# Kernel tuning notes

Hardware: AMD Instinct MI355X
Metric: run time of the kernel (lower is better)

The kernel has to match this reference:

```python
import math
import jax, jax.numpy as jnp
from jax import lax

D_MODEL = 1024
BATCH = 8
SEQ = 2048
DEPTH = 1
DEC_BATCH = 128
DEC_SEQ = 4

MIX_SSM = D_MODEL // 2
MIX_CONV = D_MODEL - MIX_SSM
SSM_GROUP_CH = 16
SSM_GROUPS = MIX_SSM // SSM_GROUP_CH
SSM_STATE = 64
CONV_K = 3
N_MEM = 256
XATTN_HEADS = 4
XATTN_HEAD_DIM = D_MODEL // XATTN_HEADS
D_FF = 256 * ((8 * D_MODEL // 3 + 255) // 256)
FFN_CONV_K = 3
EPS = 1e-6


F32 = jnp.float32


def rms_norm(x, g):
    xf = x.astype(F32)
    y = xf * lax.rsqrt(jnp.mean(xf * xf, axis=-1, keepdims=True) + EPS)
    return (y * g.astype(F32)).astype(x.dtype)


def causal_dwconv(x, w, prev):
    k = w.shape[0]
    t = x.shape[1]
    xp = jnp.concatenate([prev.astype(x.dtype), x], axis=1)
    y = xp[:, 0:t] * w[0]
    for j in range(1, k):
        y = y + xp[:, j:j + t] * w[j]
    return y, xp[:, t:]


def _complex_affine_combine(e1, e2):
    ar1, ai1, br1, bi1 = e1
    ar2, ai2, br2, bi2 = e2
    return (ar2 * ar1 - ai2 * ai1,
            ar2 * ai1 + ai2 * ar1,
            ar2 * br1 - ai2 * bi1 + br2,
            ar2 * bi1 + ai2 * br1 + bi2)


def s5_ssm(u, A_re, A_im, log_dt, B_re, B_im, C_re, C_im, D, s0):
    b, t, _ = u.shape
    G, P, N = SSM_GROUPS, SSM_GROUP_CH, SSM_STATE
    uf = u.astype(F32).reshape(b, t, G, P)
    dt = jnp.exp(log_dt.astype(F32))[:, None]
    lr = A_re.astype(F32)
    li = A_im.astype(F32)
    mag = jnp.exp(dt * lr)
    ph = dt * li
    ar = mag * jnp.cos(ph)
    ai = mag * jnp.sin(ph)
    den = lr * lr + li * li
    cr = ((ar - 1.0) * lr + ai * li) / den
    ci = (ai * lr - (ar - 1.0) * li) / den
    Br = B_re.astype(F32)
    Bi = B_im.astype(F32)
    bbr = cr[..., None] * Br - ci[..., None] * Bi
    bbi = cr[..., None] * Bi + ci[..., None] * Br
    bu_r = jnp.einsum('gnp,btgp->tbgn', bbr, uf)
    bu_i = jnp.einsum('gnp,btgp->tbgn', bbi, uf)
    a_r = jnp.broadcast_to(ar[None, None], (t, 1, G, N))
    a_i = jnp.broadcast_to(ai[None, None], (t, 1, G, N))
    acum_r, acum_i, s_r, s_i = lax.associative_scan(
        _complex_affine_combine, (a_r, a_i, bu_r, bu_i), axis=0)
    if s0 is not None:
        s0r = s0[0].astype(F32)[None]
        s0i = s0[1].astype(F32)[None]
        s_r, s_i = (s_r + acum_r * s0r - acum_i * s0i,
                    s_i + acum_r * s0i + acum_i * s0r)
    y = (jnp.einsum('gpn,tbgn->btgp', C_re.astype(F32), s_r)
         - jnp.einsum('gpn,tbgn->btgp', C_im.astype(F32), s_i)
         + D.astype(F32) * uf)
    return (y.reshape(b, t, MIX_SSM).astype(u.dtype),
            s_r[-1].astype(u.dtype), s_i[-1].astype(u.dtype))


def memory_kv(mem, g, w_k, w_v):
    b = mem.shape[0]
    m = rms_norm(mem, g)
    k = (m @ w_k).reshape(b, N_MEM, XATTN_HEADS, XATTN_HEAD_DIM)
    v = (m @ w_v).reshape(b, N_MEM, XATTN_HEADS, XATTN_HEAD_DIM)
    return k, v


def cross_attention(h, k, v, w_q, w_xo):
    b, t, _ = h.shape
    q = (h @ w_q).reshape(b, t, XATTN_HEADS, XATTN_HEAD_DIM)
    s = jnp.einsum('bthd,bmhd->bhtm', q, k.astype(q.dtype)).astype(F32) * (XATTN_HEAD_DIM ** -0.5)
    pr = jax.nn.softmax(s, axis=-1).astype(h.dtype)
    o = jnp.einsum('bhtm,bmhd->bthd', pr, v.astype(h.dtype)).reshape(b, t, XATTN_HEADS * XATTN_HEAD_DIM)
    return o @ w_xo


def decoder_layer(x, mem_k, mem_v, prev, p):
    b = x.shape[0]
    if prev is None:
        s0 = None
        conv_prev = jnp.zeros((b, CONV_K - 1, MIX_CONV), x.dtype)
        ffn_prev = jnp.zeros((b, FFN_CONV_K - 1, D_FF), x.dtype)
    else:
        s0 = (prev[0], prev[1])
        conv_prev, ffn_prev = prev[2], prev[3]

    h = rms_norm(x, p['norm_mix'])
    z = h @ p['w_in']
    u, xin, bg, cg = jnp.split(z, [MIX_SSM, MIX_SSM + MIX_CONV, MIX_SSM + 2 * MIX_CONV], axis=-1)
    y_ssm, s_re, s_im = s5_ssm(u, p['ssm_A_re'], p['ssm_A_im'], p['ssm_log_dt'], p['ssm_B_re'],
                               p['ssm_B_im'], p['ssm_C_re'], p['ssm_C_im'], p['ssm_D'], s0)
    y_ssm = jax.nn.gelu(y_ssm)
    y_ssm = y_ssm * jax.nn.sigmoid(y_ssm @ p['w_glu'] + p['b_glu'])
    conv_y, conv_buf = causal_dwconv(cg * xin, p['conv_w'], conv_prev)
    y_conv = bg * conv_y
    mixed = jnp.concatenate([rms_norm(y_ssm, p['norm_ssm_out']),
                             rms_norm(y_conv, p['norm_conv_out'])], axis=-1)
    x = x + mixed @ p['w_out']

    x = x + cross_attention(rms_norm(x, p['norm_xattn']), mem_k, mem_v, p['w_q'], p['w_xo'])

    h = rms_norm(x, p['norm_ffn'])
    a, ffn_buf = causal_dwconv(h @ p['w_up'], p['ffn_conv_w'], ffn_prev)
    x = x + (jax.nn.gelu(a) * (h @ p['w_gate'])) @ p['w_down']
    return x, (s_re, s_im, conv_buf, ffn_buf)


def setup_inputs(seed: int = 0) -> dict:
    key = jax.random.key(seed)
    ks = iter(jax.random.split(key, 48))
    L, D = DEPTH, D_MODEL
    G, N, P = SSM_GROUPS, SSM_STATE, SSM_GROUP_CH

    def nrm(shape, scale):
        return scale * jax.random.normal(next(ks), shape, F32)

    def gain(shape):
        return 1.0 + nrm(shape, 0.02)

    n_idx = jnp.arange(N, dtype=F32)
    return {
        "x_prompt": nrm((BATCH, SEQ, D), 1.0),
        "x_sample": nrm((DEC_BATCH, DEC_SEQ, D), 1.0),
        "mem_prompt": nrm((BATCH, N_MEM, D), 1.0),
        "cache_mem_k": nrm((L, DEC_BATCH, N_MEM, XATTN_HEADS, XATTN_HEAD_DIM), 1.0),
        "cache_mem_v": nrm((L, DEC_BATCH, N_MEM, XATTN_HEADS, XATTN_HEAD_DIM), 1.0),
        "state_ssm_re": nrm((L, DEC_BATCH, G, N), 0.1),
        "state_ssm_im": nrm((L, DEC_BATCH, G, N), 0.1),
        "state_conv": nrm((L, DEC_BATCH, CONV_K - 1, MIX_CONV), 1.0),
        "state_ffn_conv": nrm((L, DEC_BATCH, FFN_CONV_K - 1, D_FF), 1.0),
        "norm_mix": gain((L, D)),
        "w_in": nrm((L, D, MIX_SSM + 3 * MIX_CONV), D ** -0.5),
        "ssm_A_re": -0.5 + nrm((L, G, N), 0.01),
        "ssm_A_im": math.pi * n_idx + nrm((L, G, N), 0.01),
        "ssm_log_dt": jax.random.uniform(next(ks), (L, G), F32, math.log(1e-3), math.log(1e-1)),
        "ssm_B_re": nrm((L, G, N, P), (2 * P) ** -0.5),
        "ssm_B_im": nrm((L, G, N, P), (2 * P) ** -0.5),
        "ssm_C_re": nrm((L, G, P, N), (2 * N) ** -0.5),
        "ssm_C_im": nrm((L, G, P, N), (2 * N) ** -0.5),
        "ssm_D": nrm((L, G, P), 1.0),
        "w_glu": nrm((L, MIX_SSM, MIX_SSM), MIX_SSM ** -0.5),
        "b_glu": nrm((L, MIX_SSM), 0.02),
        "conv_w": nrm((L, CONV_K, MIX_CONV), CONV_K ** -0.5),
        "norm_ssm_out": gain((L, MIX_SSM)),
        "norm_conv_out": gain((L, MIX_CONV)),
        "w_out": nrm((L, D, D), D ** -0.5),
        "norm_xattn": gain((L, D)),
        "norm_mem": gain((L, D)),
        "w_q": nrm((L, D, XATTN_HEADS * XATTN_HEAD_DIM), D ** -0.5),
        "w_k": nrm((L, D, XATTN_HEADS * XATTN_HEAD_DIM), D ** -0.5),
        "w_v": nrm((L, D, XATTN_HEADS * XATTN_HEAD_DIM), D ** -0.5),
        "w_xo": nrm((L, XATTN_HEADS * XATTN_HEAD_DIM, D), D ** -0.5),
        "norm_ffn": gain((L, D)),
        "w_up": nrm((L, D, D_FF), D ** -0.5),
        "w_gate": nrm((L, D, D_FF), D ** -0.5),
        "ffn_conv_w": nrm((L, FFN_CONV_K, D_FF), FFN_CONV_K ** -0.5),
        "w_down": nrm((L, D_FF, D), D_FF ** -0.5),
        "norm_final": gain((D,)),
    }


def reference(x_prompt, x_sample, mem_prompt, cache_mem_k, cache_mem_v, state_ssm_re, state_ssm_im,
              state_conv, state_ffn_conv, norm_mix, w_in, ssm_A_re, ssm_A_im, ssm_log_dt, ssm_B_re,
              ssm_B_im, ssm_C_re, ssm_C_im, ssm_D, w_glu, b_glu, conv_w, norm_ssm_out, norm_conv_out,
              w_out, norm_xattn, norm_mem, w_q, w_k, w_v, w_xo, norm_ffn, w_up, w_gate, ffn_conv_w,
              w_down, norm_final):
    yp, ys = x_prompt, x_sample
    mk_p, mv_p, sre_p, sim_p, cb_p, fb_p = [], [], [], [], [], []
    sre_s, sim_s, cb_s, fb_s = [], [], [], []
    for l in range(DEPTH):
        p = dict(norm_mix=norm_mix[l], w_in=w_in[l], ssm_A_re=ssm_A_re[l], ssm_A_im=ssm_A_im[l],
                 ssm_log_dt=ssm_log_dt[l], ssm_B_re=ssm_B_re[l], ssm_B_im=ssm_B_im[l],
                 ssm_C_re=ssm_C_re[l], ssm_C_im=ssm_C_im[l], ssm_D=ssm_D[l], w_glu=w_glu[l],
                 b_glu=b_glu[l], conv_w=conv_w[l], norm_ssm_out=norm_ssm_out[l],
                 norm_conv_out=norm_conv_out[l], w_out=w_out[l], norm_xattn=norm_xattn[l],
                 w_q=w_q[l], w_xo=w_xo[l], norm_ffn=norm_ffn[l], w_up=w_up[l], w_gate=w_gate[l],
                 ffn_conv_w=ffn_conv_w[l], w_down=w_down[l])
        mk, mv = memory_kv(mem_prompt, norm_mem[l], w_k[l], w_v[l])
        yp, (a0, a1, a2, a3) = decoder_layer(yp, mk, mv, None, p)
        mk_p.append(mk); mv_p.append(mv)
        sre_p.append(a0); sim_p.append(a1); cb_p.append(a2); fb_p.append(a3)
        ys, (c0, c1, c2, c3) = decoder_layer(
            ys, cache_mem_k[l], cache_mem_v[l],
            (state_ssm_re[l], state_ssm_im[l], state_conv[l], state_ffn_conv[l]), p)
        sre_s.append(c0); sim_s.append(c1); cb_s.append(c2); fb_s.append(c3)
    yp = rms_norm(yp, norm_final)
    ys = rms_norm(ys, norm_final)
    return (yp, ys,
            jnp.stack(mk_p), jnp.stack(mv_p), jnp.stack(sre_p), jnp.stack(sim_p),
            jnp.stack(cb_p), jnp.stack(fb_p),
            jnp.stack(sre_s), jnp.stack(sim_s), jnp.stack(cb_s), jnp.stack(fb_s))
```

## Files before the change

### kernel.hip

```cpp
#include <hip/hip_runtime.h>
#include <hip/hip_cooperative_groups.h>
#include <cstdio>
#include <cstdint>
namespace cg = cooperative_groups;

#define LAS __attribute__((address_space(3)))
typedef unsigned short bf16_t;
typedef short bf16x8 __attribute__((ext_vector_type(8)));
typedef float f32x4 __attribute__((ext_vector_type(4)));
typedef float f32x2 __attribute__((ext_vector_type(2)));
typedef unsigned u32x4 __attribute__((ext_vector_type(4)));
typedef unsigned u32x2 __attribute__((ext_vector_type(2)));

constexpr int D = 1024, NP = 16384, NS = 512, MT = NP + NS;
constexpr int TP = 2048, TS = 4, BP = 8, BS = 128;
constexpr int NZ = 2048, MIX = 512, DFF = 2816, NUG = 2 * DFF;
constexpr int SG = 32, SP = 16, SN = 64, LCH = 64, NCH = TP / LCH;
constexpr int NMEM = 256, NH = 4, HD = 256;
constexpr float EPS = 1e-6f;
constexpr int NWAVES = 8, NTHREADS = 512;

constexpr size_t MiB = 1u << 20;
constexpr size_t WS_WIN = 0;
constexpr size_t WS_WKV = WS_WIN + 4 * MiB;
constexpr size_t WS_WGLU = WS_WKV + 4 * MiB;
constexpr size_t WS_WOUT = WS_WGLU + 1 * MiB;
constexpr size_t WS_WQ = WS_WOUT + 2 * MiB;
constexpr size_t WS_WXO = WS_WQ + 2 * MiB;
constexpr size_t WS_WUG = WS_WXO + 2 * MiB;
constexpr size_t WS_WDN = WS_WUG + 11 * MiB;
constexpr size_t WS_H = WS_WDN + 6 * MiB;
constexpr size_t WS_X = WS_H + 33 * MiB;
constexpr size_t WS_OV = WS_X + 66 * MiB;
constexpr size_t WS_Z = WS_OV;
constexpr size_t WS_YG = WS_Z + 66 * MiB;
constexpr size_t WS_YS = WS_YG + 17 * MiB;
constexpr size_t WS_MIXN = WS_YS + 33 * MiB;
constexpr size_t WS_Q = WS_MIXN + 33 * MiB;
constexpr size_t WS_PR = WS_Q + 33 * MiB;
constexpr size_t WS_O = WS_PR + 32 * MiB;
constexpr size_t WS_MN = WS_O + 33 * MiB;
constexpr size_t WS_KB = WS_MN + 4 * MiB;
constexpr size_t WS_VT = WS_KB + 4 * MiB;
constexpr size_t WS_SE = WS_VT + 4 * MiB;
constexpr size_t WS_SI = WS_SE + 4 * MiB;
constexpr size_t WS_BB = WS_SI + 4 * MiB;
constexpr size_t WS_AT = WS_BB + 1 * MiB;
constexpr size_t WS_BTR = WS_AT + 1 * MiB;
constexpr size_t WS_BTI = WS_BTR + 65536;
constexpr size_t WS_CT = WS_BTI + 65536;
constexpr size_t WS_OV_END1 = WS_CT + 131072;
constexpr size_t WS_UG = WS_OV;
constexpr size_t WS_ACT = WS_UG + 182 * MiB;
constexpr size_t WS_CTL = WS_ACT + 91 * MiB;
constexpr size_t WS_PART = WS_CTL + 1 * MiB;
constexpr size_t WS_END = WS_PART + 22 * MiB;
static_assert(WS_OV_END1 <= WS_CTL, "overlay");
static_assert(WS_END <= 512 * MiB, "workspace");

constexpr size_t O_YP = 0;
constexpr size_t O_YS = O_YP + (size_t)NP * D;
constexpr size_t O_MK = O_YS + (size_t)NS * D;
constexpr size_t O_MV = O_MK + (size_t)BP * NMEM * D;
constexpr size_t O_SRP = O_MV + (size_t)BP * NMEM * D;
constexpr size_t O_SIP = O_SRP + (size_t)BP * SG * SN;
constexpr size_t O_CP = O_SIP + (size_t)BP * SG * SN;
constexpr size_t O_FP = O_CP + (size_t)BP * 2 * MIX;
constexpr size_t O_SRS = O_FP + (size_t)BP * 2 * DFF;
constexpr size_t O_SIS = O_SRS + (size_t)BS * SG * SN;
constexpr size_t O_CS = O_SIS + (size_t)BS * SG * SN;
constexpr size_t O_FS = O_CS + (size_t)BS * 2 * MIX;
constexpr size_t O_END = O_FS + (size_t)BS * 2 * DFF;

constexpr int RING_BYTES = 131072, XCH_OFF = RING_BYTES, LDS_BYTES = 147456;

typedef __bf16 bf16x2_t __attribute__((ext_vector_type(2)));
__device__ __forceinline__ unsigned cvt_pk_bf16(float lo, float hi) { const f32x2 v = {lo, hi}; const bf16x2_t b = __builtin_convertvector(v, bf16x2_t); return __builtin_bit_cast(unsigned, b); }
__device__ __forceinline__ float bf_lo(unsigned w) { return __uint_as_float(w << 16); }
__device__ __forceinline__ float bf_hi(unsigned w) { return __uint_as_float(w & 0xffff0000u); }
__device__ __forceinline__ float wave_sum(float v) {
#pragma unroll
    for (int o = 1; o < 64; o <<= 1) v += __shfl_xor(v, o);
    return v;
}
__device__ __forceinline__ float fast_exp(float x) { return __builtin_amdgcn_exp2f(x * 1.4426950408889634f); }
__device__ __forceinline__ float gelu_tanh(float x) {
    const float z = 0.7978845608028654f * (x + 0.044715f * x * x * x);
    return x * __builtin_amdgcn_rcpf(1.0f + fast_exp(-2.0f * z));
}
__device__ __forceinline__ float sigmoidf(float a) { return __builtin_amdgcn_rcpf(1.0f + fast_exp(-a)); }

namespace pg8 {
constexpr int BM = 256, BK = 64, HALF = 128, HTB = HALF * BK * 2;
__host__ __device__ __forceinline__ int lds_byte(int r, int c) { const int st = (r >> 4) * 2 + (c >> 5), rr = r & 15, cc = c & 31, ob = rr * 64 + cc * 2; return st * 1024 + (ob ^ (((ob >> 9) & 1) << 5)); }
__host__ __device__ __forceinline__ void stage_rc(int b, int& R, int& C) { const int st = b / 1024, sb = b % 1024, swz = sb ^ (((sb >> 9) & 1) << 5); R = (st >> 1) * 16 + swz / 64; C = (st & 1) * 32 + (swz % 64) / 2; }
__host__ __device__ __forceinline__ int perm32(int rho) { const int n = rho >> 4, i = rho & 15; return 8 * (i >> 2) + 4 * n + (i & 3); }

struct Unit { int pm, pn, kind, nt, ks; const char* A; const char* B; };

__device__ __forceinline__ void order_map(int L, int nM, int nN, int& pm, int& pn) {
    const int nwg = nM * nN; int wgid = L;
    { const int q = nwg / 8, r = nwg % 8, xcd = wgid % 8, off = wgid / 8; wgid = (xcd < r ? xcd * (q + 1) : r * (q + 1) + (xcd - r) * q) + off; }
    const int nig = 8 * nN, gid = wgid / nig, fm = gid * 8, gsz = (nM - fm) < 8 ? (nM - fm) : 8;
    pm = fm + ((wgid % nig) % gsz); pn = (wgid % nig) / gsz;
}

template <class Epi, class Sched>
__device__ __forceinline__ void gemm_phase(LAS unsigned char* lds, const int lda, const int ldb, const Sched& S, Epi& E) {
    int tid_l = threadIdx.x; asm volatile("" : "+v"(tid_l));
// ... 81 lines not shown
#undef PG8_WAIT_L
#undef PG8_BAR
#undef PG8_SCHED
}
}
using pg8::Unit;
typedef f32x4 Acc[2][2][4][2];

struct Sched2 {
    int G, c; int nM0, nN0, nt0, nM1, nN1, nt1, ks1, pm1;
    const char* A0; const char* B0; const char* A1; const char* B1; size_t a_pm, b_pn;
    __device__ __forceinline__ bool next(int i, Unit& u) const {
        const int L = i * G + c, n0 = nM0 * nN0, n1 = nM1 * nN1 * ks1;
        if (L >= n0 + n1) return false;
        if (L < n0) { pg8::order_map(L, nM0, nN0, u.pm, u.pn); u.kind = 0; u.nt = nt0; u.ks = 0; u.A = A0 + (size_t)u.pm * a_pm; u.B = B0 + (size_t)u.pn * b_pn; }
        else { const int j = L - n0, ks = j % ks1, t = j / ks1; u.pm = pm1 + t % nM1; u.pn = t / nM1; u.kind = 1; u.nt = nt1; u.ks = ks;
               u.A = A1 + (size_t)u.pm * a_pm + (size_t)ks * nt1 * 128; u.B = B1 + (size_t)u.pn * b_pn + (size_t)ks * nt1 * 128; }
        return true;
    }
};

#define EPI_ROWS(...) _Pragma("unroll") for (int ai = 0; ai < 2; ++ai) _Pragma("unroll") for (int m = 0; m < 4; ++m) { const int row = u.pm * 256 + ai * 128 + wr * 64 + m * 16 + fr; \
    _Pragma("unroll") for (int bj = 0; bj < 2; ++bj) { const int col = u.pn * 256 + bj * 128 + wc * 32 + fq * 8; const f32x4 v0 = acc[ai][bj][m][0], v1 = acc[ai][bj][m][1]; __VA_ARGS__ } }

__device__ __forceinline__ u32x4 pack8(f32x4 v0, f32x4 v1) { u32x4 w; w.x = cvt_pk_bf16(v0[0], v0[1]); w.y = cvt_pk_bf16(v0[2], v0[3]); w.z = cvt_pk_bf16(v1[0], v1[1]); w.w = cvt_pk_bf16(v1[2], v1[3]); return w; }

struct EpiP1 {
    bf16_t* Z; float* outK; float* outV; bf16_t* KB; bf16_t* VT;
    __device__ __forceinline__ void operator()(Acc& acc, const Unit& u, int wr, int wc, int fr, int fq) const {
        if (u.kind == 0) {
            EPI_ROWS( *(u32x4*)(Z + (size_t)row * NZ + col) = pack8(v0, v1); )
        } else if (u.pn < 4) {
            EPI_ROWS( float* o = outK + (size_t)row * D + col; *(f32x4*)o = v0; *(f32x4*)(o + 4) = v1; *(u32x4*)(KB + (size_t)row * D + col) = pack8(v0, v1); )
        } else {
            EPI_ROWS( const int vc = col - 1024; float* o = outV + (size_t)row * D + vc; *(f32x4*)o = v0; *(f32x4*)(o + 4) = v1;
                      const int h = vc >> 8, d0 = vc & 255, key = row & 255; bf16_t* vt = VT + ((size_t)(u.pm * NH + h) * HD + d0) * NMEM + key;
                      const u32x4 w = pack8(v0, v1);
                      vt[0 * NMEM] = (bf16_t)(w.x & 0xffff); vt[1 * NMEM] = (bf16_t)(w.x >> 16); vt[2 * NMEM] = (bf16_t)(w.y & 0xffff); vt[3 * NMEM] = (bf16_t)(w.y >> 16);
                      vt[4 * NMEM] = (bf16_t)(w.z & 0xffff); vt[5 * NMEM] = (bf16_t)(w.z >> 16); vt[6 * NMEM] = (bf16_t)(w.w & 0xffff); vt[7 * NMEM] = (bf16_t)(w.w >> 16); )
        }
    }
};
struct EpiGlu {
    const bf16_t* YG; const float* bias; float* YS;
    __device__ __forceinline__ void operator()(Acc& acc, const Unit& u, int wr, int wc, int fr, int fq) const {
        EPI_ROWS( const u32x4 yw = *(const u32x4*)(YG + (size_t)row * MIX + col); const f32x4 b0 = *(const f32x4*)(bias + col), b1 = *(const f32x4*)(bias + col + 4);
                  f32x4 o0, o1;
                  o0[0] = bf_lo(yw.x) * sigmoidf(v0[0] + b0[0]); o0[1] = bf_hi(yw.x) * sigmoidf(v0[1] + b0[1]); o0[2] = bf_lo(yw.y) * sigmoidf(v0[2] + b0[2]); o0[3] = bf_hi(yw.y) * sigmoidf(v0[3] + b0[3]);
                  o1[0] = bf_lo(yw.z) * sigmoidf(v1[0] + b1[0]); o1[1] = bf_hi(yw.z) * sigmoidf(v1[1] + b1[1]); o1[2] = bf_lo(yw.w) * sigmoidf(v1[2] + b1[2]); o1[3] = bf_hi(yw.w) * sigmoidf(v1[3] + b1[3]);
                  float* o = YS + (size_t)row * MIX + col; *(f32x4*)o = o0; *(f32x4*)(o + 4) = o1; )
    }
};
struct EpiRes {
    const float* xp; float* X; float* PART; int first;
    __device__ __forceinline__ void operator()(Acc& acc, const Unit& u, int wr, int wc, int fr, int fq) const {
        if (u.kind == 0) {
            EPI_ROWS( const float* b = first ? xp + (size_t)row * D : (const float*)(X + (size_t)row * D);
                      const f32x4 r0 = *(const f32x4*)(b + col), r1 = *(const f32x4*)(b + col + 4);
                      float* o = X + (size_t)row * D + col; *(f32x4*)o = r0 + v0; *(f32x4*)(o + 4) = r1 + v1; )
        } else {
            EPI_ROWS( float* o = PART + ((size_t)u.ks * NS + (row - NP)) * D + col; *(f32x4*)o = v0; *(f32x4*)(o + 4) = v1; )
        }
    }
};
struct EpiQ {
    bf16_t* Q; float* PART;
    __device__ __forceinline__ void operator()(Acc& acc, const Unit& u, int wr, int wc, int fr, int fq) const {
        if (u.kind == 0) {
            EPI_ROWS( *(u32x4*)(Q + (size_t)row * D + col) = pack8(v0 * 0.0625f, v1 * 0.0625f); )
        } else {
            EPI_ROWS( float* o = PART + ((size_t)u.ks * NS + (row - NP)) * D + col; *(f32x4*)o = v0 * 0.0625f; *(f32x4*)(o + 4) = v1 * 0.0625f; )
        }
    }
};
struct EpiBf {
    bf16_t* O; int ld; float scale;
    __device__ __forceinline__ void operator()(Acc& acc, const Unit& u, int wr, int wc, int fr, int fq) const {
        EPI_ROWS( *(u32x4*)(O + (size_t)row * ld + col) = pack8(v0 * scale, v1 * scale); )
    }
};
struct EpiSoftmax {
    bf16_t* PR; LAS unsigned char* lds;
    __device__ __forceinline__ void operator()(Acc& acc, const Unit& u, int wr, int wc, int fr, int fq) const {
        LAS f32x2* X = (LAS f32x2*)(lds + XCH_OFF);
#pragma unroll
        for (int ai = 0; ai < 2; ++ai)
#pragma unroll
            for (int m = 0; m < 4; ++m) {
                float mx = -3.0e38f;
#pragma unroll
                for (int bj = 0; bj < 2; ++bj)
#pragma unroll
                    for (int n = 0; n < 2; ++n) { const f32x4 x = acc[ai][bj][m][n]; mx = fmaxf(mx, fmaxf(fmaxf(x[0], x[1]), fmaxf(x[2], x[3]))); }
                mx = fmaxf(mx, __shfl_xor(mx, 16)); mx = fmaxf(mx, __shfl_xor(mx, 32));
                float s = 0.f;
#pragma unroll
                for (int bj = 0; bj < 2; ++bj)
#pragma unroll
                    for (int n = 0; n < 2; ++n) { f32x4 x = acc[ai][bj][m][n];
                        x[0] = fast_exp(x[0] - mx); x[1] = fast_exp(x[1] - mx); x[2] = fast_exp(x[2] - mx); x[3] = fast_exp(x[3] - mx);
                        s += (x[0] + x[1]) + (x[2] + x[3]); acc[ai][bj][m][n] = x; }
                s += __shfl_xor(s, 16); s += __shfl_xor(s, 32);
                if (fq == 0) X[(ai * 128 + wr * 64 + m * 16 + fr) * 4 + wc] = (f32x2){mx, s};
            }
        asm volatile("s_waitcnt lgkmcnt(0)" ::: "memory"); __builtin_amdgcn_s_barrier(); asm volatile("" ::: "memory");
#pragma unroll
        for (int ai = 0; ai < 2; ++ai)
#pragma unroll
            for (int m = 0; m < 4; ++m) {
                const int rl = ai * 128 + wr * 64 + m * 16 + fr;
                const f32x2 a = X[rl * 4 + 0], b = X[rl * 4 + 1], c = X[rl * 4 + 2], d = X[rl * 4 + 3];
                const float M = fmaxf(fmaxf(a.x, b.x), fmaxf(c.x, d.x));
                const float tot = a.y * fast_exp(a.x - M) + b.y * fast_exp(b.x - M) + c.y * fast_exp(c.x - M) + d.y * fast_exp(d.x - M);
                const float own = wc == 0 ? a.x : (wc == 1 ? b.x : (wc == 2 ? c.x : d.x));
                const float f = fast_exp(own - M) / tot;
                bf16_t* prow = PR + ((size_t)(u.pm * NH + u.pn) * 256 + rl) * 256;
#pragma unroll
                for (int bj = 0; bj < 2; ++bj) { const int col = bj * 128 + wc * 32 + fq * 8; *(u32x4*)(prow + col) = pack8(acc[ai][bj][m][0] * f, acc[ai][bj][m][1] * f); }
                asm volatile("" ::: "memory");
            }
    }
};

#ifndef ONLY
#define ONLY -1
#endif
#define PH(k) (ONLY < 0 || ONLY == (k))
#define GSYNC() xcd_barrier(xb)
struct Args { const float* in[37]; float* out; unsigned char* ws; };

__device__ __forceinline__ void transpose_item(const float* W, int K, int N, bf16_t* WT, int row_off, LAS float* scr, int item, int lane) {
// ... 218 lines not shown
    asm volatile("s_waitcnt vmcnt(0)" ::: "memory");
    __syncthreads();
    if (threadIdx.x == 0) {
        unsigned* bar = b.bar;
        __builtin_amdgcn_s_waitcnt(0);
        unsigned nloc = b.st[0], nx = b.st[1];
        if (nloc == 0u) { xcd_barrier_complete(bar, b.x, nloc, nx); b.st[0] = nloc; b.st[1] = nx; }
        const unsigned old = xb_add(&bar[XB_XSUB(b.x)], 1u);
        const unsigned gen = old / nloc;
        if (old + 1u == (gen + 1u) * nloc) {
            __builtin_amdgcn_fence(__ATOMIC_RELEASE, "agent");
            asm volatile("s_waitcnt vmcnt(0)" ::: "memory");
            const unsigned og = xb_add(&bar[XB_TOP], 1u);
            const unsigned tg = og / nx;
            if (og + 1u == (tg + 1u) * nx) xb_add(&bar[XB_TOPGEN], 1u);
            else XB_SPIN(xb_ld(&bar[XB_TOPGEN]) == tg, bar);
            __builtin_amdgcn_fence(__ATOMIC_ACQUIRE, "agent");
            xb_add(&bar[XB_XGEN(b.x)], 1u);
            asm volatile("s_waitcnt vmcnt(0)" ::: "memory");
        } else {
            XB_SPIN(xb_ld(&bar[XB_XGEN(b.x)]) == gen, bar);
            __builtin_amdgcn_fence(__ATOMIC_ACQUIRE, "agent");
            asm volatile("s_waitcnt vmcnt(0)" ::: "memory");
        }
    }
    __syncthreads();
}

__device__ __forceinline__ const float* ld_in(int k) {
    const __attribute__((address_space(4))) unsigned long long* t = (const __attribute__((address_space(4))) unsigned long long*)__builtin_amdgcn_kernarg_segment_ptr();
    asm volatile("" : "+s"(t));
    return (const float*)t[k];
}
__global__ void __launch_bounds__(NTHREADS, 2) hymba_fwd(Args args) {
    extern __shared__ __attribute__((aligned(16))) unsigned char lds_raw[];
    LAS unsigned char* lds = (LAS unsigned char*)lds_raw;
    cg::grid_group grid = cg::this_grid();
    const int tid = threadIdx.x, lane = tid & 63, wave = __builtin_amdgcn_readfirstlane(tid >> 6);
    const int G = gridDim.x, bx = blockIdx.x;
    const int gw = bx * NWAVES + wave, NGW = G * NWAVES;
#define IN(k) ld_in(k)
    unsigned char* ws = (unsigned char*)ld_in(38); float* out = (float*)ld_in(37);
    unsigned* barw = (unsigned*)(ws + WS_CTL);
    volatile LAS unsigned* bst = (volatile LAS unsigned*)(lds + XCH_OFF + 8192);
    if (bx == 0) for (int i = tid; i < XCD_BAR_WORDS; i += NTHREADS) barw[i] = 0u;
    if (tid < 2) bst[tid] = 0u;
    bf16_t* WIN = (bf16_t*)(ws + WS_WIN); bf16_t* WKV = (bf16_t*)(ws + WS_WKV); bf16_t* WGLU = (bf16_t*)(ws + WS_WGLU); bf16_t* WOUT = (bf16_t*)(ws + WS_WOUT);
    bf16_t* WQ = (bf16_t*)(ws + WS_WQ); bf16_t* WXO = (bf16_t*)(ws + WS_WXO); bf16_t* WUG = (bf16_t*)(ws + WS_WUG); bf16_t* WDN = (bf16_t*)(ws + WS_WDN);
    bf16_t* H = (bf16_t*)(ws + WS_H); float* X = (float*)(ws + WS_X);
    bf16_t* Z = (bf16_t*)(ws + WS_Z); bf16_t* YG = (bf16_t*)(ws + WS_YG); float* YS = (float*)(ws + WS_YS); bf16_t* MIXN = (bf16_t*)(ws + WS_MIXN);
    bf16_t* Q = (bf16_t*)(ws + WS_Q); bf16_t* PR = (bf16_t*)(ws + WS_PR); bf16_t* O = (bf16_t*)(ws + WS_O);
    bf16_t* MN = (bf16_t*)(ws + WS_MN); bf16_t* KB = (bf16_t*)(ws + WS_KB); bf16_t* VT = (bf16_t*)(ws + WS_VT);
    float* SE = (float*)(ws + WS_SE); float* SI = (float*)(ws + WS_SI); float* BB = (float*)(ws + WS_BB); float* AT = (float*)(ws + WS_AT);
    float* PART = (float*)(ws + WS_PART);
    bf16_t* BTR = (bf16_t*)(ws + WS_BTR); bf16_t* BTI = (bf16_t*)(ws + WS_BTI); bf16_t* CT = (bf16_t*)(ws + WS_CT);
    bf16_t* UG = (bf16_t*)(ws + WS_UG); bf16_t* ACT = (bf16_t*)(ws + WS_ACT);

    if (PH(0)) {
        const float* x_prompt = IN(0); const float* x_sample = IN(1); const float* mem_prompt = IN(2); const float* norm_mix = IN(9); const float* w_in = IN(10);
        const float* C_re = IN(16); const float* C_im = IN(17);
        const float* A_re = IN(11); const float* A_im = IN(12); const float* log_dt = IN(13); const float* B_re = IN(14); const float* B_im = IN(15);
        const float* w_glu = IN(19); const float* w_out = IN(24); const float* norm_mem = IN(26); const float* w_q = IN(27); const float* w_k = IN(28); const float* w_v = IN(29); const float* w_xo = IN(30);
        const float* w_up = IN(32); const float* w_gate = IN(33); const float* w_down = IN(35);
        LAS float* scr = (LAS float*)(lds + wave * 16384);
        constexpr int I_IN = 16 * 64, I_D = 16 * 32, I_GLU = 8 * 16, I_UP = 16 * 88, I_DN = 44 * 32;
        constexpr int NITEMS = I_IN + 5 * I_D + I_GLU + 2 * I_UP + I_DN;
        for (int it = gw; it < NITEMS; it += NGW) {
            int r = it;
            if (r < I_IN) { transpose_item(w_in, D, NZ, WIN, 0, scr, r, lane); continue; } r -= I_IN;
            if (r < I_D) { transpose_item(w_k, D, D, WKV, 0, scr, r, lane); continue; } r -= I_D;
            if (r < I_D) { transpose_item(w_v, D, D, WKV, D, scr, r, lane); continue; } r -= I_D;
            if (r < I_D) { transpose_item(w_out, D, D, WOUT, 0, scr, r, lane); continue; } r -= I_D;
            if (r < I_D) { transpose_item(w_q, D, D, WQ, 0, scr, r, lane); continue; } r -= I_D;
            if (r < I_D) { transpose_item(w_xo, D, D, WXO, 0, scr, r, lane); continue; } r -= I_D;
            if (r < I_GLU) { transpose_item(w_glu, MIX, MIX, WGLU, 0, scr, r, lane); continue; } r -= I_GLU;
            if (r < I_UP) { transpose_item(w_up, D, DFF, WUG, 0, scr, r, lane); continue; } r -= I_UP;
            if (r < I_UP) { transpose_item(w_gate, D, DFF, WUG, DFF, scr, r, lane); continue; } r -= I_UP;
            transpose_item(w_down, DFF, D, WDN, 0, scr, r, lane);
        }
        for (int m = gw; m < MT; m += NGW) rms_row_bf16(m < NP ? x_prompt + (size_t)m * D : x_sample + (size_t)(m - NP) * D, norm_mix, H + (size_t)m * D, lane);
        for (int m = gw; m < BP * NMEM; m += NGW) rms_row_bf16(mem_prompt + (size_t)m * D, norm_mem, MN + (size_t)m * D, lane);
        for (size_t i = (size_t)bx * NTHREADS + tid; i < (size_t)NS * D / 4; i += (size_t)G * NTHREADS) { ((f32x4*)(X + (size_t)NP * D))[i] = ((const f32x4*)x_sample)[i]; }
        const int gt = bx * NTHREADS + tid;
        if (gt < SG * SN) {
            const int g = gt / SN;
            const float dt = expf(log_dt[g]), lr = A_re[gt], li = A_im[gt];
            const float mag = expf(dt * lr), ph = dt * li;
            double th = (double)ph * (1.0 / 1024.0), t2 = th * th;
            double c = 1.0 - t2 * (0.5 - t2 * (1.0 / 24.0 - t2 * (1.0 / 720.0)));
            double s = th * (1.0 - t2 * (1.0 / 6.0 - t2 * (1.0 / 120.0 - t2 * (1.0 / 5040.0))));
#pragma unroll 1
            for (int k = 0; k < 10; ++k) { const double c2 = c * c - s * s, s2 = 2.0 * c * s; c = c2; s = s2; }
            const float ar = mag * (float)c, ai = mag * (float)s;
            const float den = lr * lr + li * li;
            const float cr = ((ar - 1.0f) * lr + ai * li) / den, ci = (ai * lr - (ar - 1.0f) * li) / den;
#pragma unroll
            for (int p = 0; p < 16; ++p) { const float br = B_re[(size_t)gt * SP + p], bi = B_im[(size_t)gt * SP + p];
                const float bbr = cr * br - ci * bi, bbi = cr * bi + ci * br;
                BB[(size_t)gt * 32 + p] = bbr; BB[(size_t)gt * 32 + 16 + p] = bbi;
                BTR[(size_t)gt * 16 + p] = (bf16_t)(cvt_pk_bf16(bbr, 0.f) & 0xffff); BTI[(size_t)gt * 16 + p] = (bf16_t)(cvt_pk_bf16(bbi, 0.f) & 0xffff); }
            float pr = ar, pi = ai;
#pragma unroll 1
            for (int k = 0; k < 6; ++k) { const float r2 = pr * pr - pi * pi, i2 = 2.0f * pr * pi; pr = r2; pi = i2; }
            *(f32x4*)(AT + (size_t)gt * 4) = (f32x4){ar, ai, pr, pi};
        }
        if (gt < SG * SP * SN) {
            const float cre = C_re[gt], cim = C_im[gt];
            ((unsigned*)CT)[gt] = cvt_pk_bf16(cre, -cim);
        }
    }
    grid.sync();
    const XcdBarrier xb = xcd_barrier_post(barw, bst);

    if (PH(1)) {
        Sched2 S{G, bx, MT / 256, NZ / 256, 16, BP, 8, 16, 1, 0, (const char*)H, (const char*)WIN, (const char*)MN, (const char*)WKV, (size_t)256 * D * 2, (size_t)256 * D * 2};
        EpiP1 E{Z, out + O_MK, out + O_MV, KB, VT};
        pg8::gemm_phase(lds, D, D, S, E);
    }
    GSYNC();

    if (PH(2)) {
        const float* st_re = IN(5); const float* st_im = IN(6); const float* st_conv = IN(7); const float* C_re = IN(16); const float* C_im = IN(17); const float* Dssm = IN(18); const float* conv_w = IN(21); const float* norm_conv = IN(23);
        {
            SsmTab T; int gcur = -1;
            for (int task = gw; task < BP * SG * NCH; task += NGW) {
                const int c = task % NCH, g = (task / NCH) % SG, b = task / (NCH * SG);
                if (g != gcur) { ssm_load_tab(T, g, BTR, BTI, CT, AT, Dssm, lane, false); gcur = g; }
                float sr = 0.f, si = 0.f;
#ifdef OLD_PASS1
                ssm_tile<false>(Z + (size_t)(b * TP + c * LCH) * NZ + g * SP, LCH, sr, si, BB, AT, C_re, C_im, Dssm, g, nullptr, lane);
#else
                ssm_chunk<false>(lds + wave * 16384, Z + (size_t)(b * TP + c * LCH) * NZ + g * SP, sr, si, T, nullptr, lane);
#endif
                float* e = SE + ((size_t)(b * SG + g) * NCH + c) * 128; e[lane] = sr; e[64 + lane] = si;
            }
// ... 44 lines not shown
            const f32x4 at = *(const f32x4*)(AT + (size_t)(g * SN + lane) * 4); const float aLr = at[2], aLi = at[3];
            float sr = 0.f, si = 0.f;
            for (int c = 0; c < NCH; ++c) {
                float* sip = SI + ((size_t)(b * SG + g) * NCH + c) * 128; sip[lane] = sr; sip[64 + lane] = si;
                const float* e = SE + ((size_t)(b * SG + g) * NCH + c) * 128; const float er = e[lane], ei = e[64 + lane];
                const float nr = aLr * sr - aLi * si + er, ni = aLr * si + aLi * sr + ei; sr = nr; si = ni;
            }
            out[O_SRP + (size_t)(b * SG + g) * SN + lane] = sr; out[O_SIP + (size_t)(b * SG + g) * SN + lane] = si;
        }
    }
    GSYNC();

    if (PH(4)) {
        const float* C_re = IN(16); const float* C_im = IN(17); const float* Dssm = IN(18);
        SsmTab T; int gcur = -1;
        for (int task = gw; task < BP * SG * NCH; task += NGW) {
            const int c = task % NCH, g = (task / NCH) % SG, b = task / (NCH * SG);
            if (g != gcur) { ssm_load_tab(T, g, BTR, BTI, CT, AT, Dssm, lane, true); gcur = g; }
            const float* sip = SI + ((size_t)(b * SG + g) * NCH + c) * 128; float sr = sip[lane], si = sip[64 + lane];
#ifdef OLD_PASS2
            ssm_tile<true>(Z + (size_t)(b * TP + c * LCH) * NZ + g * SP, LCH, sr, si, BB, AT, C_re, C_im, Dssm, g, YG + (size_t)(b * TP + c * LCH) * MIX, lane);
#else
            ssm_chunk<true>(lds + wave * 16384, Z + (size_t)(b * TP + c * LCH) * NZ + g * SP, sr, si, T, YG + (size_t)(b * TP + c * LCH) * MIX + g * SP, lane);
#endif
        }
    }
    GSYNC();

    if (PH(5)) {
        const float* b_glu = IN(20);
        Sched2 S{G, bx, MT / 256, MIX / 256, 8, 0, 0, 4, 1, 0, (const char*)YG, (const char*)WGLU, nullptr, nullptr, (size_t)256 * MIX * 2, (size_t)256 * MIX * 2};
        EpiGlu E{YG, b_glu, YS};
        pg8::gemm_phase(lds, MIX, MIX, S, E);
    }
    GSYNC();

    if (PH(6)) {
        const float* norm_ssm = IN(22);
        for (int r = gw; r < MT; r += NGW) {
            const f32x4* yr = (const f32x4*)(YS + (size_t)r * MIX) + lane; const f32x4 a = yr[0], b = yr[64];
            const float ss = (a[0] * a[0] + a[1] * a[1]) + (a[2] * a[2] + a[3] * a[3]) + (b[0] * b[0] + b[1] * b[1]) + (b[2] * b[2] + b[3] * b[3]);
            const float rstd = 1.0f / sqrtf(wave_sum(ss) * (1.0f / MIX) + EPS);
            const f32x4 ga = ((const f32x4*)norm_ssm)[lane], gb = ((const f32x4*)norm_ssm)[lane + 64];
            u32x2 w0, w1; w0.x = cvt_pk_bf16(a[0] * rstd * ga[0], a[1] * rstd * ga[1]); w0.y = cvt_pk_bf16(a[2] * rstd * ga[2], a[3] * rstd * ga[3]);
            w1.x = cvt_pk_bf16(b[0] * rstd * gb[0], b[1] * rstd * gb[1]); w1.y = cvt_pk_bf16(b[2] * rstd * gb[2], b[3] * rstd * gb[3]);
            u32x2* o8 = (u32x2*)(MIXN + (size_t)r * D) + lane; o8[0] = w0; o8[64] = w1;
        }
    }
    GSYNC();

    if (PH(7)) {
        const float* x_prompt = IN(0);
        Sched2 S{G, bx, NP / 256, D / 256, 16, NS / 256, D / 256, 4, 4, NP / 256, (const char*)MIXN, (const char*)WOUT, (const char*)MIXN, (const char*)WOUT, (size_t)256 * D * 2, (size_t)256 * D * 2};
        EpiRes E{x_prompt, X, PART, 1};
        pg8::gemm_phase(lds, D, D, S, E);
    }
    GSYNC();

    if (PH(8)) for (int m = gw; m < MT; m += NGW) { if (m >= NP) add_parts(X + (size_t)m * D, PART + (size_t)(m - NP) * D, 4, (size_t)NS * D, lane); rms_row_bf16(X + (size_t)m * D, IN(25), H + (size_t)m * D, lane); }
    GSYNC();

    if (PH(9)) {
        Sched2 S{G, bx, NP / 256, D / 256, 16, NS / 256, D / 256, 4, 4, NP / 256, (const char*)H, (const char*)WQ, (const char*)H, (const char*)WQ, (size_t)256 * D * 2, (size_t)256 * D * 2};
        EpiQ E{Q, PART};
        pg8::gemm_phase(lds, D, D, S, E);
    }
    GSYNC();

    if (PH(10)) {
        const float* cache_k = IN(3); const float* cache_v = IN(4);
        struct SchedQK { int G, c; const char* Q; const char* KB;
            __device__ __forceinline__ bool next(int i, Unit& u) const { const int L = i * G + c; if (L >= 64 * NH) return false; pg8::order_map(L, 64, NH, u.pm, u.pn); u.kind = 0; u.nt = 4; u.ks = 0;
                u.A = Q + ((size_t)u.pm * 256 * D + (size_t)u.pn * HD) * 2; u.B = KB + ((size_t)(u.pm >> 3) * NMEM * D + (size_t)u.pn * HD) * 2; return true; } };
        SchedQK S{G, bx, (const char*)Q, (const char*)KB};
        EpiSoftmax E{PR, lds};
#ifndef NO_QK
        pg8::gemm_phase(lds, D, D, S, E);
#endif

#ifndef NO_SATT
        LAS float* sc = (LAS float*)lds;
        LAS float* pr = (LAS float*)(lds + 4096);
        LAS float* po = (LAS float*)(lds + 8192);
        for (int unit = bx; unit < BS * NH; unit += G) {
            const int b = unit / NH, h = unit % NH;
            float q[4][4];
#pragma unroll
            for (int qi = 0; qi < 4; ++qi) { const float* qp = PART + (size_t)(b * TS + qi) * D + h * HD + 4 * lane; const f32x4 w = (*(const f32x4*)qp + *(const f32x4*)(qp + (size_t)NS * D)) + (*(const f32x4*)(qp + (size_t)2 * NS * D) + *(const f32x4*)(qp + (size_t)3 * NS * D)); q[qi][0] = w[0]; q[qi][1] = w[1]; q[qi][2] = w[2]; q[qi][3] = w[3]; }
            const float* kbase = cache_k + ((size_t)(b * NMEM) * NH + h) * HD + 4 * lane;
            const float* vbase = cache_v + ((size_t)(b * NMEM) * NH + h) * HD + 4 * lane;
#pragma unroll 1
            for (int blk = 0; blk < 2; ++blk) {
                const int key0 = wave * 32 + blk * 16;
                float v[64];
#pragma unroll
                for (int k = 0; k < 16; ++k) { const f32x4 kv = *(const f32x4*)(kbase + (size_t)(key0 + k) * NH * HD);
#pragma unroll
                    for (int qi = 0; qi < 4; ++qi) v[k * 4 + qi] = (kv[0] * q[qi][0] + kv[1] * q[qi][1]) + (kv[2] * q[qi][2] + kv[3] * q[qi][3]); }
                const float s = treduce64(v, lane);
                sc[(lane & 3) * 256 + key0 + (lane >> 2)] = s;
            }
            __syncthreads();
            {
                const int qi = lane & 3, kb = lane >> 2; float sv[16]; float mx = -3.0e38f;
#pragma unroll
                for (int j = 0; j < 16; ++j) { sv[j] = sc[qi * 256 + kb + 16 * j]; mx = fmaxf(mx, sv[j]); }
                mx = fmaxf(mx, __shfl_xor(mx, 4)); mx = fmaxf(mx, __shfl_xor(mx, 8)); mx = fmaxf(mx, __shfl_xor(mx, 16)); mx = fmaxf(mx, __shfl_xor(mx, 32));
                float sum = 0.f;
#pragma unroll
                for (int j = 0; j < 16; ++j) { sv[j] = fast_exp(sv[j] - mx); sum += sv[j]; }
                sum += __shfl_xor(sum, 4); sum += __shfl_xor(sum, 8); sum += __shfl_xor(sum, 16); sum += __shfl_xor(sum, 32);
                const float inv = 1.0f / sum;
                if (wave == 0) {
#pragma unroll
                    for (int j = 0; j < 16; ++j) pr[qi * 256 + kb + 16 * j] = sv[j] * inv; }
            }
            __syncthreads();
            {
                float o[4][4];
#pragma unroll
                for (int qi = 0; qi < 4; ++qi) { o[qi][0] = 0.f; o[qi][1] = 0.f; o[qi][2] = 0.f; o[qi][3] = 0.f; }
#pragma unroll 8
                for (int k = 0; k < 32; ++k) { const int key = wave * 32 + k; const f32x4 vv = *(const f32x4*)(vbase + (size_t)key * NH * HD);
#pragma unroll
                    for (int qi = 0; qi < 4; ++qi) { const float pp = pr[qi * 256 + key]; o[qi][0] = fmaf(pp, vv[0], o[qi][0]); o[qi][1] = fmaf(pp, vv[1], o[qi][1]); o[qi][2] = fmaf(pp, vv[2], o[qi][2]); o[qi][3] = fmaf(pp, vv[3], o[qi][3]); } }
#pragma unroll
                for (int qi = 0; qi < 4; ++qi) *(LAS f32x4*)(po + (wave * 4 + qi) * 256 + 4 * lane) = (f32x4){o[qi][0], o[qi][1], o[qi][2], o[qi][3]};
            }
            __syncthreads();
            {
                const int idx = tid * 2, qi = idx >> 8, d = idx & 255; float a0 = 0.f, a1 = 0.f;
#pragma unroll
                for (int w = 0; w < 8; ++w) { const f32x2 t2 = *(LAS f32x2*)(po + (w * 4 + qi) * 256 + d); a0 += t2[0]; a1 += t2[1]; }
                *(unsigned*)(O + (size_t)(NP + b * TS + qi) * D + h * HD + d) = cvt_pk_bf16(a0, a1);
            }
        }
#endif
    }
    GSYNC();

    if (PH(11)) {
        struct SchedPV { int G, c; const char* PR; const char* VT;
            __device__ __forceinline__ bool next(int i, Unit& u) const { const int L = i * G + c; if (L >= 64 * NH) return false; pg8::order_map(L, 64, NH, u.pm, u.pn); u.kind = 0; u.nt = 4; u.ks = 0;
                u.A = PR + (size_t)(u.pm * NH + u.pn) * 256 * 256 * 2; u.B = VT + (size_t)((u.pm >> 3) * NH + u.pn) * HD * NMEM * 2; return true; } };
        SchedPV S{G, bx, (const char*)PR, (const char*)VT};
        EpiBf E{O, D, 1.0f};
        pg8::gemm_phase(lds, NMEM, NMEM, S, E);
    }
    GSYNC();

    if (PH(12)) {
        Sched2 S{G, bx, NP / 256, D / 256, 16, NS / 256, D / 256, 4, 4, NP / 256, (const char*)O, (const char*)WXO, (const char*)O, (const char*)WXO, (size_t)256 * D * 2, (size_t)256 * D * 2};
        EpiRes E{nullptr, X, PART, 0};
        pg8::gemm_phase(lds, D, D, S, E);
    }
    GSYNC();

    if (PH(13)) for (int m = gw; m < MT; m += NGW) { if (m >= NP) add_parts(X + (size_t)m * D, PART + (size_t)(m - NP) * D, 4, (size_t)NS * D, lane); rms_row_bf16(X + (size_t)m * D, IN(31), H + (size_t)m * D, lane); }
    GSYNC();

    if (PH(14)) {
        Sched2 S{G, bx, MT / 256, NUG / 256, 16, 0, 0, 4, 1, 0, (const char*)H, (const char*)WUG, nullptr, nullptr, (size_t)256 * D * 2, (size_t)256 * D * 2};
        EpiBf E{UG, NUG, 1.0f};
        pg8::gemm_phase(lds, D, D, S, E);
    }
    GSYNC();

    if (PH(15)) {
        const float* st_ffn = IN(8); const float* ffn_conv_w = IN(34);
        constexpr int NV = DFF / 8;
        const size_t total = (size_t)MT * NV;
        for (size_t idx = (size_t)bx * NTHREADS + tid; idx < total; idx += (size_t)G * NTHREADS) {
            const int r = (int)(idx / NV), c0 = (int)(idx % NV) * 8;
            int b, t, T; const float* prev; float* fout;
            if (r < NP) { b = r / TP; t = r % TP; prev = nullptr; fout = out + O_FP + (size_t)b * 2 * DFF; T = TP; }
            else { const int rs = r - NP; b = rs / TS; t = rs % TS; prev = st_ffn + (size_t)b * 2 * DFF; fout = out + O_FS + (size_t)b * 2 * DFF; T = TS; }
            float p[3][8];
#pragma unroll
            for (int k = 0; k < 3; ++k) {
                const int tt = t - k;
                if (tt >= 0) { const u32x4 uw = *(const u32x4*)(UG + (size_t)(r - k) * NUG + c0);
                    p[k][0] = bf_lo(uw.x); p[k][1] = bf_hi(uw.x); p[k][2] = bf_lo(uw.y); p[k][3] = bf_hi(uw.y); p[k][4] = bf_lo(uw.z); p[k][5] = bf_hi(uw.z); p[k][6] = bf_lo(uw.w); p[k][7] = bf_hi(uw.w); }
                else if (prev) { const float* pp = prev + (size_t)(2 + tt) * DFF + c0; const f32x4 a = *(const f32x4*)pp, bq = *(const f32x4*)(pp + 4);
                    p[k][0] = a[0]; p[k][1] = a[1]; p[k][2] = a[2]; p[k][3] = a[3]; p[k][4] = bq[0]; p[k][5] = bq[1]; p[k][6] = bq[2]; p[k][7] = bq[3]; }
                else {
#pragma unroll
                    for (int j = 0; j < 8; ++j) p[k][j] = 0.f; }
            }
            const u32x4 gw4 = *(const u32x4*)(UG + (size_t)r * NUG + DFF + c0);
            const float gt8[8] = {bf_lo(gw4.x), bf_hi(gw4.x), bf_lo(gw4.y), bf_hi(gw4.y), bf_lo(gw4.z), bf_hi(gw4.z), bf_lo(gw4.w), bf_hi(gw4.w)};
            float a8[8];
#pragma unroll
            for (int j = 0; j < 8; ++j) { const float w0 = ffn_conv_w[c0 + j], w1 = ffn_conv_w[DFF + c0 + j], w2 = ffn_conv_w[2 * DFF + c0 + j];
                a8[j] = gelu_tanh(w0 * p[2][j] + w1 * p[1][j] + w2 * p[0][j]) * gt8[j]; }
            u32x4 w; w.x = cvt_pk_bf16(a8[0], a8[1]); w.y = cvt_pk_bf16(a8[2], a8[3]); w.z = cvt_pk_bf16(a8[4], a8[5]); w.w = cvt_pk_bf16(a8[6], a8[7]);
            *(u32x4*)(ACT + (size_t)r * DFF + c0) = w;
            if (t >= T - 2) { float* fo = fout + (size_t)(t - (T - 2)) * DFF + c0; *(f32x4*)fo = (f32x4){p[0][0], p[0][1], p[0][2], p[0][3]}; *(f32x4*)(fo + 4) = (f32x4){p[0][4], p[0][5], p[0][6], p[0][7]}; }
        }
    }
    GSYNC();

    if (PH(16)) {
        Sched2 S{G, bx, NP / 256, D / 256, DFF / 64, NS / 256, D / 256, 4, DFF / 256, NP / 256, (const char*)ACT, (const char*)WDN, (const char*)ACT, (const char*)WDN, (size_t)256 * DFF * 2, (size_t)256 * DFF * 2};
        EpiRes E{nullptr, X, PART, 0};
        pg8::gemm_phase(lds, DFF, DFF, S, E);
    }
    GSYNC();

    if (PH(17)) for (int m = gw; m < MT; m += NGW) { if (m >= NP) add_parts(X + (size_t)m * D, PART + (size_t)(m - NP) * D, DFF / 256, (size_t)NS * D, lane); rms_row_f32(X + (size_t)m * D, IN(36), out + (size_t)m * D, lane); }
}

extern "C" void kernel_launch(void* const* d_in, const int* in_sizes, int n_in, void* d_out, int out_size, void* d_ws, size_t ws_size, hipStream_t stream) {
    static int grid = 0;
    if (grid == 0) {
        if (n_in != 37 || (size_t)out_size != O_END || ws_size < WS_END) { fprintf(stderr, "kernel_launch: unexpected sizes n_in %d out %d ws %zu\n", n_in, out_size, ws_size); grid = -1; return; }
        int dev = 0, cus = 0, per_cu = 0;
        (void)hipGetDevice(&dev); (void)hipDeviceGetAttribute(&cus, hipDeviceAttributeMultiprocessorCount, dev);
        (void)hipFuncSetAttribute((const void*)hymba_fwd, hipFuncAttributeMaxDynamicSharedMemorySize, LDS_BYTES);
        (void)hipOccupancyMaxActiveBlocksPerMultiprocessor(&per_cu, (const void*)hymba_fwd, NTHREADS, LDS_BYTES);
        if (per_cu < 1) { fprintf(stderr, "kernel_launch: occupancy query reports %d blocks per CU\n", per_cu); per_cu = 1; }
        (void)hipGetLastError();
        grid = cus;
        if (grid % 8) grid -= grid % 8;
    }
    if (grid < 0) return;
    Args a{};
    for (int i = 0; i < 37; ++i) a.in[i] = (const float*)d_in[i];
    a.out = (float*)d_out; a.ws = (unsigned char*)d_ws;
    void* kargs[] = {&a};
    hipError_t e = hipLaunchCooperativeKernel((const void*)hymba_fwd, dim3(grid), dim3(NTHREADS), kargs, LDS_BYTES, stream);
    if (e != hipSuccess) fprintf(stderr, "cooperative launch failed: %s (grid %d)\n", hipGetErrorString(e), grid);
}
```

Measured before the change: 1.192 ms.

## Fold prompt-row RMSNorm into residual GEMM epilogues via deferred scaling

The residual-add epilogues of the mixer output and cross-attention output projections now also write the gain-scaled, unnormalized activation as bf16 into H. They accumulate each row's sum of squares into a workspace buffer with atomics. The following Q and up/gate GEMM epilogues then apply the 1/rms factor per row, so the separate row-wise RMSNorm pass over prompt rows is dropped and only the sample rows still get a standalone norm. This removes a full read/write sweep of the prompt activations per norm, in exchange for atomics, extra epilogue work, and bf16 rounding applied before normalization.

```diff
diff --git a/kernel.hip b/kernel.hip
--- a/kernel.hip
+++ b/kernel.hip
@@ -54,7 +54,8 @@
 constexpr size_t WS_ACT = WS_UG + 182 * MiB;
 constexpr size_t WS_CTL = WS_ACT + 91 * MiB;
 constexpr size_t WS_PART = WS_CTL + 1 * MiB;
-constexpr size_t WS_END = WS_PART + 22 * MiB;
+constexpr size_t WS_SSQ = WS_PART + 22 * MiB;
+constexpr size_t WS_END = WS_SSQ + 1 * MiB;
 static_assert(WS_OV_END1 <= WS_CTL, "overlay");
 static_assert(WS_END <= 512 * MiB, "workspace");
 
@@ -242,31 +243,57 @@
     }
 };
 struct EpiRes {
-    const float* xp; float* X; float* PART; int first;
+    const float* xp; float* X; float* PART; int first; bf16_t* Hn; const float* g; float* ssq;
     __device__ __forceinline__ void operator()(Acc& acc, const Unit& u, int wr, int wc, int fr, int fq) const {
         if (u.kind == 0) {
-            EPI_ROWS( const float* b = first ? xp + (size_t)row * D : (const float*)(X + (size_t)row * D);
-                      const f32x4 r0 = *(const f32x4*)(b + col), r1 = *(const f32x4*)(b + col + 4);
-                      float* o = X + (size_t)row * D + col; *(f32x4*)o = r0 + v0; *(f32x4*)(o + 4) = r1 + v1; )
+            f32x4 gv[2][2];
+            if (Hn) {
+#pragma unroll
+                for (int bj = 0; bj < 2; ++bj) { const int col = u.pn * 256 + bj * 128 + wc * 32 + fq * 8; gv[bj][0] = *(const f32x4*)(g + col); gv[bj][1] = *(const f32x4*)(g + col + 4); }
+            }
+#pragma unroll
+            for (int ai = 0; ai < 2; ++ai)
+#pragma unroll
+                for (int m = 0; m < 4; ++m) { const int row = u.pm * 256 + ai * 128 + wr * 64 + m * 16 + fr; float ss = 0.f;
+#pragma unroll
+                    for (int bj = 0; bj < 2; ++bj) { const int col = u.pn * 256 + bj * 128 + wc * 32 + fq * 8;
+                        const float* b = first ? xp + (size_t)row * D : (const float*)(X + (size_t)row * D);
+                        const f32x4 r0 = *(const f32x4*)(b + col) + acc[ai][bj][m][0], r1 = *(const f32x4*)(b + col + 4) + acc[ai][bj][m][1];
+                        float* o = X + (size_t)row * D + col; *(f32x4*)o = r0; *(f32x4*)(o + 4) = r1;
+                        if (Hn) { *(u32x4*)(Hn + (size_t)row * D + col) = pack8(r0 * gv[bj][0], r1 * gv[bj][1]);
+                            ss += (r0[0] * r0[0] + r0[1] * r0[1]) + (r0[2] * r0[2] + r0[3] * r0[3]) + (r1[0] * r1[0] + r1[1] * r1[1]) + (r1[2] * r1[2] + r1[3] * r1[3]); } }
+                    if (Hn) { ss += __shfl_xor(ss, 16); ss += __shfl_xor(ss, 32); if (fq == 0) unsafeAtomicAdd(ssq + row, ss); }
+                    asm volatile("" ::: "memory"); }
         } else {
             EPI_ROWS( float* o = PART + ((size_t)u.ks * NS + (row - NP)) * D + col; *(f32x4*)o = v0; *(f32x4*)(o + 4) = v1; )
         }
     }
 };
 struct EpiQ {
-    bf16_t* Q; float* PART;
+    bf16_t* Q; float* PART; const float* ssq;
     __device__ __forceinline__ void operator()(Acc& acc, const Unit& u, int wr, int wc, int fr, int fq) const {
         if (u.kind == 0) {
-            EPI_ROWS( *(u32x4*)(Q + (size_t)row * D + col) = pack8(v0 * 0.0625f, v1 * 0.0625f); )
+#pragma unroll
+            for (int ai = 0; ai < 2; ++ai)
+#pragma unroll
+                for (int m = 0; m < 4; ++m) { const int row = u.pm * 256 + ai * 128 + wr * 64 + m * 16 + fr; const float sc = 0.0625f / sqrtf(ssq[row] * (1.0f / D) + EPS);
+#pragma unroll
+                    for (int bj = 0; bj < 2; ++bj) { const int col = u.pn * 256 + bj * 128 + wc * 32 + fq * 8; *(u32x4*)(Q + (size_t)row * D + col) = pack8(acc[ai][bj][m][0] * sc, acc[ai][bj][m][1] * sc); } }
         } else {
             EPI_ROWS( float* o = PART + ((size_t)u.ks * NS + (row - NP)) * D + col; *(f32x4*)o = v0 * 0.0625f; *(f32x4*)(o + 4) = v1 * 0.0625f; )
         }
     }
 };
 struct EpiBf {
-    bf16_t* O; int ld; float scale;
+    bf16_t* O; int ld; float scale; const float* ssq;
     __device__ __forceinline__ void operator()(Acc& acc, const Unit& u, int wr, int wc, int fr, int fq) const {
-        EPI_ROWS( *(u32x4*)(O + (size_t)row * ld + col) = pack8(v0 * scale, v1 * scale); )
+#pragma unroll
+        for (int ai = 0; ai < 2; ++ai)
+#pragma unroll
+            for (int m = 0; m < 4; ++m) { const int row = u.pm * 256 + ai * 128 + wr * 64 + m * 16 + fr;
+                const float sc = (ssq && row < NP) ? scale / sqrtf(ssq[row] * (1.0f / D) + EPS) : scale;
+#pragma unroll
+                for (int bj = 0; bj < 2; ++bj) { const int col = u.pn * 256 + bj * 128 + wc * 32 + fq * 8; *(u32x4*)(O + (size_t)row * ld + col) = pack8(acc[ai][bj][m][0] * sc, acc[ai][bj][m][1] * sc); } }
     }
 };
 struct EpiSoftmax {
@@ -591,7 +618,7 @@
     bf16_t* Q = (bf16_t*)(ws + WS_Q); bf16_t* PR = (bf16_t*)(ws + WS_PR); bf16_t* O = (bf16_t*)(ws + WS_O);
     bf16_t* MN = (bf16_t*)(ws + WS_MN); bf16_t* KB = (bf16_t*)(ws + WS_KB); bf16_t* VT = (bf16_t*)(ws + WS_VT);
     float* SE = (float*)(ws + WS_SE); float* SI = (float*)(ws + WS_SI); float* BB = (float*)(ws + WS_BB); float* AT = (float*)(ws + WS_AT);
-    float* PART = (float*)(ws + WS_PART);
+    float* PART = (float*)(ws + WS_PART); float* SSQ = (float*)(ws + WS_SSQ);
     bf16_t* BTR = (bf16_t*)(ws + WS_BTR); bf16_t* BTI = (bf16_t*)(ws + WS_BTI); bf16_t* CT = (bf16_t*)(ws + WS_CT);
     bf16_t* UG = (bf16_t*)(ws + WS_UG); bf16_t* ACT = (bf16_t*)(ws + WS_ACT);
 
@@ -620,6 +647,7 @@
         for (int m = gw; m < MT; m += NGW) rms_row_bf16(m < NP ? x_prompt + (size_t)m * D : x_sample + (size_t)(m - NP) * D, norm_mix, H + (size_t)m * D, lane);
         for (int m = gw; m < BP * NMEM; m += NGW) rms_row_bf16(mem_prompt + (size_t)m * D, norm_mem, MN + (size_t)m * D, lane);
         for (size_t i = (size_t)bx * NTHREADS + tid; i < (size_t)NS * D / 4; i += (size_t)G * NTHREADS) { ((f32x4*)(X + (size_t)NP * D))[i] = ((const f32x4*)x_sample)[i]; }
+        for (int i = bx * NTHREADS + tid; i < 2 * NP; i += G * NTHREADS) SSQ[i] = 0.f;
         const int gt = bx * NTHREADS + tid;
         if (gt < SG * SN) {
             const int g = gt / SN;
@@ -770,17 +798,17 @@
     if (PH(7)) {
         const float* x_prompt = IN(0);
         Sched2 S{G, bx, NP / 256, D / 256, 16, NS / 256, D / 256, 4, 4, NP / 256, (const char*)MIXN, (const char*)WOUT, (const char*)MIXN, (const char*)WOUT, (size_t)256 * D * 2, (size_t)256 * D * 2};
-        EpiRes E{x_prompt, X, PART, 1};
+        EpiRes E{x_prompt, X, PART, 1, H, IN(25), SSQ};
         pg8::gemm_phase(lds, D, D, S, E);
     }
     GSYNC();
 
-    if (PH(8)) for (int m = gw; m < MT; m += NGW) { if (m >= NP) add_parts(X + (size_t)m * D, PART + (size_t)(m - NP) * D, 4, (size_t)NS * D, lane); rms_row_bf16(X + (size_t)m * D, IN(25), H + (size_t)m * D, lane); }
+    if (PH(8)) for (int m = NP + gw; m < MT; m += NGW) { add_parts(X + (size_t)m * D, PART + (size_t)(m - NP) * D, 4, (size_t)NS * D, lane); rms_row_bf16(X + (size_t)m * D, IN(25), H + (size_t)m * D, lane); }
     GSYNC();
 
     if (PH(9)) {
         Sched2 S{G, bx, NP / 256, D / 256, 16, NS / 256, D / 256, 4, 4, NP / 256, (const char*)H, (const char*)WQ, (const char*)H, (const char*)WQ, (size_t)256 * D * 2, (size_t)256 * D * 2};
-        EpiQ E{Q, PART};
+        EpiQ E{Q, PART, SSQ};
         pg8::gemm_phase(lds, D, D, S, E);
     }
     GSYNC();
@@ -862,24 +890,24 @@
             __device__ __forceinline__ bool next(int i, Unit& u) const { const int L = i * G + c; if (L >= 64 * NH) return false; pg8::order_map(L, 64, NH, u.pm, u.pn); u.kind = 0; u.nt = 4; u.ks = 0;
                 u.A = PR + (size_t)(u.pm * NH + u.pn) * 256 * 256 * 2; u.B = VT + (size_t)((u.pm >> 3) * NH + u.pn) * HD * NMEM * 2; return true; } };
         SchedPV S{G, bx, (const char*)PR, (const char*)VT};
-        EpiBf E{O, D, 1.0f};
+        EpiBf E{O, D, 1.0f, nullptr};
         pg8::gemm_phase(lds, NMEM, NMEM, S, E);
     }
     GSYNC();
 
     if (PH(12)) {
         Sched2 S{G, bx, NP / 256, D / 256, 16, NS / 256, D / 256, 4, 4, NP / 256, (const char*)O, (const char*)WXO, (const char*)O, (const char*)WXO, (size_t)256 * D * 2, (size_t)256 * D * 2};
-        EpiRes E{nullptr, X, PART, 0};
+        EpiRes E{nullptr, X, PART, 0, H, IN(31), SSQ + NP};
         pg8::gemm_phase(lds, D, D, S, E);
     }
     GSYNC();
 
-    if (PH(13)) for (int m = gw; m < MT; m += NGW) { if (m >= NP) add_parts(X + (size_t)m * D, PART + (size_t)(m - NP) * D, 4, (size_t)NS * D, lane); rms_row_bf16(X + (size_t)m * D, IN(31), H + (size_t)m * D, lane); }
+    if (PH(13)) for (int m = NP + gw; m < MT; m += NGW) { add_parts(X + (size_t)m * D, PART + (size_t)(m - NP) * D, 4, (size_t)NS * D, lane); rms_row_bf16(X + (size_t)m * D, IN(31), H + (size_t)m * D, lane); }
     GSYNC();
 
     if (PH(14)) {
         Sched2 S{G, bx, MT / 256, NUG / 256, 16, 0, 0, 4, 1, 0, (const char*)H, (const char*)WUG, nullptr, nullptr, (size_t)256 * D * 2, (size_t)256 * D * 2};
-        EpiBf E{UG, NUG, 1.0f};
+        EpiBf E{UG, NUG, 1.0f, SSQ + NP};
         pg8::gemm_phase(lds, D, D, S, E);
     }
     GSYNC();
@@ -920,7 +948,7 @@
 
     if (PH(16)) {
         Sched2 S{G, bx, NP / 256, D / 256, DFF / 64, NS / 256, D / 256, 4, DFF / 256, NP / 256, (const char*)ACT, (const char*)WDN, (const char*)ACT, (const char*)WDN, (size_t)256 * DFF * 2, (size_t)256 * DFF * 2};
-        EpiRes E{nullptr, X, PART, 0};
+        EpiRes E{nullptr, X, PART, 0, nullptr, nullptr, nullptr};
         pg8::gemm_phase(lds, DFF, DFF, S, E);
     }
     GSYNC();
```

Result: faster. 1.166 ms (-2.2%).
